# Optimization experiments

Hardware: AMD Instinct MI355X
Metric: run time of the kernel (lower is better)

## Reference

```python
"""One inference step of a 2-layer YOCO-style hybrid decoder trunk (prompt group + sample group, shared weights).

Layer pattern (DEPTH=2): layer 0 = chunked causal gMLP token mixer + ConvFFN + per-layer embedding;
shared K/V (RMSNorm + one K/V projection + partial rotary on K) is computed once from the stream after layer 0;
layer 1 = sliding-window (128) grouped-query attention with learned per-head sinks reading that shared K/V
+ ConvFFN + per-layer embedding; final RMSNorm.

Inputs:
  x_prompt (BATCH, SEQ, D_MODEL), x_sample (DEC_BATCH, DEC_SEQ, D_MODEL)
  state_ffn_conv (DEPTH, DEC_BATCH, CONV_W-1, D_FF): last up-projected gate rows of each layer's ConvFFN
  cache_k_win, cache_v_win (DEC_BATCH, WINDOW, N_KV_HEADS, HEAD_DIM): shared K/V of positions PAST_LEN-WINDOW..PAST_LEN-1 (K already rotated)
  p_prompt (DEPTH, BATCH, SEQ, PLE_DIM), p_sample (DEPTH, DEC_BATCH, DEC_SEQ, PLE_DIM)
  weights (see setup_inputs)
Output tuple:
  y_prompt (BATCH, SEQ, D_MODEL)
  y_sample (DEC_BATCH, DEC_SEQ, D_MODEL)
  new_gm_v_sample (N_A_LAYERS, DEC_BATCH, DEC_SEQ, GM_HALF): normalised v rows of the open gMLP chunk
  new_conv_prompt (DEPTH, BATCH, CONV_W-1, D_FF)
  new_conv_sample (DEPTH, DEC_BATCH, CONV_W-1, D_FF)
  new_k_prompt, new_v_prompt (BATCH, WINDOW, N_KV_HEADS, HEAD_DIM): last WINDOW shared K/V rows
  new_k_sample, new_v_sample (DEC_BATCH, DEC_SEQ, N_KV_HEADS, HEAD_DIM): shared K/V rows of the new tokens
"""
import jax, jax.numpy as jnp
from jax import lax

D_MODEL = 1024
BATCH = 4
SEQ = 8192
DEPTH = 2
DEC_BATCH = 128
DEC_SEQ = 4
PAST_LEN = 16384

N_A_LAYERS = DEPTH // 2
N_B_LAYERS = DEPTH - N_A_LAYERS
CHUNK = 128
GM_HALF = 2 * D_MODEL
GM_GROUPS = 8
GM_GROUP_DIM = GM_HALF // GM_GROUPS
HEAD_DIM = 64
N_HEADS = D_MODEL // HEAD_DIM
N_KV_HEADS = N_HEADS // 8
Q_PER_KV = N_HEADS // N_KV_HEADS
WINDOW = 128
ROT_DIM = HEAD_DIM // 4
ROPE_THETA = 500000.0
D_FF = 2816
CONV_W = 3
PLE_DIM = 256
EPS = 1e-6
NEG_INF = -1e30


def rmsnorm(x, w):
    xf = x.astype(jnp.float32)
    y = xf * lax.rsqrt(jnp.mean(xf * xf, axis=-1, keepdims=True) + EPS)
    return (y * w.astype(jnp.float32)).astype(x.dtype)


def partial_rope(x, pos):
    half = ROT_DIM // 2
    inv_freq = ROPE_THETA ** (-jnp.arange(half, dtype=jnp.float32) / half)
    ang = pos.astype(jnp.float32)[:, None] * inv_freq[None, :]
    cos = jnp.cos(ang)[None, :, None, :].astype(x.dtype)
    sin = jnp.sin(ang)[None, :, None, :].astype(x.dtype)
    x1 = x[..., :half]
    x2 = x[..., half:ROT_DIM]
    return jnp.concatenate([x1 * cos - x2 * sin, x2 * cos + x1 * sin, x[..., ROT_DIM:]], axis=-1)


def chunk_gmlp(h, w_in, v_norm, w_s, b_s, w_out, chunk_len):
    B, T, _ = h.shape
    z = jax.nn.gelu(h @ w_in)
    u, v = z[..., :GM_HALF], z[..., GM_HALF:]
    v = rmsnorm(v, v_norm)
    n = T // chunk_len
    L = chunk_len
    causal = jnp.tril(jnp.ones((L, L), dtype=bool))
    ws = jnp.where(causal[None], w_s[:, :L, :L], 0).astype(v.dtype)
    vb = v.reshape(B, n, L, GM_GROUPS, GM_GROUP_DIM)
    mixed = jnp.einsum('gts,bnsgc->bntgc', ws, vb) + b_s[:, :L].T[None, None, :, :, None].astype(v.dtype)
    out = u * mixed.reshape(B, T, GM_HALF)
    return out @ w_out, v


def conv_ffn(h, conv_state, w_gate, w_up, conv_w, conv_b, w_down):
    T = h.shape[1]
    g = h @ w_gate
    gp = jnp.concatenate([conv_state.astype(g.dtype), g], axis=1)
    conv = conv_b.astype(g.dtype)
    for k in range(CONV_W):
        conv = conv + gp[:, k:k + T] * conv_w[k]
    act = jax.nn.gelu(conv) * (h @ w_up)
    return act @ w_down, gp[:, T:]


def band_attention(q, k, v, sinks, k_past, v_past):
    B, T = q.shape[0], q.shape[1]
    if k_past is None:
        nb = T // WINDOW
        lq = WINDOW
        pad = jnp.zeros((B, WINDOW, N_KV_HEADS, HEAD_DIM), k.dtype)
        kp = jnp.concatenate([pad, k], axis=1).reshape(B, nb + 1, WINDOW, N_KV_HEADS, HEAD_DIM)
        vp = jnp.concatenate([pad, v], axis=1).reshape(B, nb + 1, WINDOW, N_KV_HEADS, HEAD_DIM)
        kb = jnp.concatenate([kp[:, :-1], kp[:, 1:]], axis=2)
        vb = jnp.concatenate([vp[:, :-1], vp[:, 1:]], axis=2)
        block_ok = (jnp.arange(nb)[:, None, None] > 0) | (jnp.arange(2 * WINDOW)[None, None, :] >= WINDOW)
    else:
        nb = 1
        lq = T
        kb = jnp.concatenate([k_past.astype(k.dtype), k], axis=1)[:, None]
        vb = jnp.concatenate([v_past.astype(v.dtype), v], axis=1)[:, None]
        block_ok = jnp.ones((1, 1, WINDOW + T), dtype=bool)
    lk = WINDOW + lq
    qi = jnp.arange(lq)[:, None]
    sj = jnp.arange(lk)[None, :]
    mask = ((sj > qi) & (sj <= qi + WINDOW))[None] & block_ok
    qb = q.reshape(B, nb, lq, N_KV_HEADS, Q_PER_KV, HEAD_DIM)
    s = jnp.einsum('bnqkgd,bnskd->bnkgqs', qb, kb, preferred_element_type=jnp.float32) * (HEAD_DIM ** -0.5)
    s = jnp.where(mask[None, :, None, None], s, NEG_INF)
    sink = jnp.broadcast_to(sinks.astype(jnp.float32).reshape(1, 1, N_KV_HEADS, Q_PER_KV, 1, 1), s.shape[:-1] + (1,))
    p = jax.nn.softmax(jnp.concatenate([s, sink], axis=-1), axis=-1)[..., :-1].astype(vb.dtype)
    o = jnp.einsum('bnkgqs,bnskd->bnqkgd', p, vb)
    return o.reshape(B, T, N_HEADS * HEAD_DIM)


def setup_inputs(seed: int = 0) -> dict:
    key = jax.random.key(seed)
    ks = jax.random.split(key, 32)

    def nrm(k, shape, scale=1.0):
        return jax.random.normal(k, shape, jnp.float32) * scale

    def gain(k, shape):
        return 1.0 + 0.05 * jax.random.normal(k, shape, jnp.float32)

    kv_dim = N_KV_HEADS * HEAD_DIM
    return {
        "x_prompt": nrm(ks[0], (BATCH, SEQ, D_MODEL)),
        "x_sample": nrm(ks[1], (DEC_BATCH, DEC_SEQ, D_MODEL)),
        "state_ffn_conv": nrm(ks[2], (DEPTH, DEC_BATCH, CONV_W - 1, D_FF)),
        "cache_k_win": nrm(ks[3], (DEC_BATCH, WINDOW, N_KV_HEADS, HEAD_DIM)),
        "cache_v_win": nrm(ks[4], (DEC_BATCH, WINDOW, N_KV_HEADS, HEAD_DIM)),
        "p_prompt": nrm(ks[5], (DEPTH, BATCH, SEQ, PLE_DIM)),
        "p_sample": nrm(ks[6], (DEPTH, DEC_BATCH, DEC_SEQ, PLE_DIM)),
        "norm_mix": gain(ks[7], (DEPTH, D_MODEL)),
        "gm_w_in": nrm(ks[8], (N_A_LAYERS, D_MODEL, 2 * GM_HALF), D_MODEL ** -0.5),
        "gm_v_norm": gain(ks[9], (N_A_LAYERS, GM_HALF)),
        "gm_w_s": nrm(ks[10], (N_A_LAYERS, GM_GROUPS, CHUNK, CHUNK), CHUNK ** -0.5),
        "gm_b_s": 1.0 + 0.1 * nrm(ks[11], (N_A_LAYERS, GM_GROUPS, CHUNK)),
        "gm_w_out": nrm(ks[12], (N_A_LAYERS, GM_HALF, D_MODEL), GM_HALF ** -0.5),
        "kv_norm": gain(ks[13], (D_MODEL,)),
        "w_kv": nrm(ks[14], (D_MODEL, 2 * kv_dim), D_MODEL ** -0.5),
        "w_q": nrm(ks[15], (N_B_LAYERS, D_MODEL, N_HEADS * HEAD_DIM), D_MODEL ** -0.5),
        "attn_sinks": nrm(ks[16], (N_B_LAYERS, N_HEADS), 0.5),
        "w_o": nrm(ks[17], (N_B_LAYERS, N_HEADS * HEAD_DIM, D_MODEL), (N_HEADS * HEAD_DIM) ** -0.5),
        "norm_ffn": gain(ks[18], (DEPTH, D_MODEL)),
        "ffn_w_gate": nrm(ks[19], (DEPTH, D_MODEL, D_FF), D_MODEL ** -0.5),
        "ffn_w_up": nrm(ks[20], (DEPTH, D_MODEL, D_FF), D_MODEL ** -0.5),
        "ffn_conv_w": nrm(ks[21], (DEPTH, CONV_W, D_FF), CONV_W ** -0.5),
        "ffn_conv_b": nrm(ks[22], (DEPTH, D_FF), 0.02),
        "ffn_w_down": nrm(ks[23], (DEPTH, D_FF, D_MODEL), D_FF ** -0.5),
        "ple_norm": gain(ks[24], (DEPTH, D_MODEL)),
        "ple_w_gate": nrm(ks[25], (DEPTH, D_MODEL, D_MODEL), D_MODEL ** -0.5),
        "ple_w_proj": nrm(ks[26], (DEPTH, PLE_DIM, D_MODEL), PLE_DIM ** -0.5),
        "final_norm": gain(ks[27], (D_MODEL,)),
    }


def reference(x_prompt, x_sample, state_ffn_conv, cache_k_win, cache_v_win, p_prompt, p_sample,
              norm_mix, gm_w_in, gm_v_norm, gm_w_s, gm_b_s, gm_w_out, kv_norm, w_kv, w_q, attn_sinks, w_o,
              norm_ffn, ffn_w_gate, ffn_w_up, ffn_conv_w, ffn_conv_b, ffn_w_down,
              ple_norm, ple_w_gate, ple_w_proj, final_norm):
    kv_dim = N_KV_HEADS * HEAD_DIM

    def shared_kv(x, pos):
        B, T, _ = x.shape
        kv = rmsnorm(x, kv_norm) @ w_kv
        k = partial_rope(kv[..., :kv_dim].reshape(B, T, N_KV_HEADS, HEAD_DIM), pos)
        v = kv[..., kv_dim:].reshape(B, T, N_KV_HEADS, HEAD_DIM)
        return k, v

    def trunk(x, p, conv_state, k_past, v_past, pos, chunk_len):
        B, T, _ = x.shape
        gm_v, new_conv = [], []
        k = v = None
        for i in range(DEPTH):
            h = rmsnorm(x, norm_mix[i])
            if i < N_A_LAYERS:
                mix, v_rows = chunk_gmlp(h, gm_w_in[i], gm_v_norm[i], gm_w_s[i], gm_b_s[i], gm_w_out[i], chunk_len)
                gm_v.append(v_rows)
            else:
                j = i - N_A_LAYERS
                q = partial_rope((h @ w_q[j]).reshape(B, T, N_HEADS, HEAD_DIM), pos)
                mix = band_attention(q, k, v, attn_sinks[j], k_past, v_past) @ w_o[j]
            x = x + mix
            h = rmsnorm(x, norm_ffn[i])
            ffn, cs = conv_ffn(h, conv_state[i], ffn_w_gate[i], ffn_w_up[i], ffn_conv_w[i], ffn_conv_b[i], ffn_w_down[i])
            new_conv.append(cs)
            x = x + ffn
            gate = jax.nn.sigmoid(rmsnorm(x, ple_norm[i]) @ ple_w_gate[i])
            x = x + (p[i] @ ple_w_proj[i]) * gate
            if i == N_A_LAYERS - 1:
                k, v = shared_kv(x, pos)
        return rmsnorm(x, final_norm), gm_v, new_conv, k, v

    zero_conv = jnp.zeros((DEPTH, x_prompt.shape[0], CONV_W - 1, D_FF), x_prompt.dtype)
    pos_prompt = jnp.arange(SEQ, dtype=jnp.int32)
    pos_sample = PAST_LEN + jnp.arange(DEC_SEQ, dtype=jnp.int32)

    y_prompt, _, conv_p, k_p, v_p = trunk(x_prompt, p_prompt, zero_conv, None, None, pos_prompt, CHUNK)
    y_sample, gm_s, conv_s, k_s, v_s = trunk(x_sample, p_sample, state_ffn_conv, cache_k_win, cache_v_win,
                                             pos_sample, DEC_SEQ)

    new_gm_v_sample = jnp.stack(gm_s, axis=0)
    new_conv_prompt = jnp.stack(conv_p, axis=0)
    new_conv_sample = jnp.stack(conv_s, axis=0)
    new_k_prompt = k_p[:, -WINDOW:]
    new_v_prompt = v_p[:, -WINDOW:]
    return (y_prompt, y_sample, new_gm_v_sample, new_conv_prompt, new_conv_sample,
            new_k_prompt, new_v_prompt, k_s, v_s)
```

## Files before the change

### kernel.hip

```cpp
#include <hip/hip_runtime.h>
#include <hip/hip_cooperative_groups.h>
#include <cstdio>
#include <cstdint>
namespace cg = cooperative_groups;

#define LAS __attribute__((address_space(3)))
typedef unsigned short bf16_t;
typedef short bf16x8 __attribute__((ext_vector_type(8)));
typedef float f32x4 __attribute__((ext_vector_type(4)));
typedef float f32x2 __attribute__((ext_vector_type(2)));
typedef unsigned u32x4 __attribute__((ext_vector_type(4)));
typedef unsigned u32x2 __attribute__((ext_vector_type(2)));

constexpr int DM = 1024, SEQ = 8192, MP = 32768, MS = 512, MT = MP + MS;
constexpr int GH = 2048, DFF = 2816, PLE = 256, KVD = 128;
constexpr float EPS = 1e-6f;
constexpr float LOG2E = 1.4426950408889634f;

constexpr size_t MiB = 1u << 20;
constexpr size_t WS_ROPE = 1 * MiB;
constexpr size_t WS_WTRIL = 2 * MiB;
constexpr size_t WS_SSA = 3 * MiB;
constexpr size_t WS_SSB = 6 * MiB;
constexpr size_t WS_VSS = 9 * MiB;
constexpr size_t WS_HG = 14 * MiB;
constexpr size_t WS_C0 = 25 * MiB;
constexpr size_t WS_U0 = 36 * MiB;
constexpr size_t WS_KB = 47 * MiB;
constexpr size_t WS_VB = 56 * MiB;
constexpr size_t WS_WIN = 66 * MiB;
constexpr size_t WS_WOUT = 74 * MiB;
constexpr size_t WS_WGU0 = 78 * MiB;
constexpr size_t WS_WD0 = 100 * MiB;
constexpr size_t WS_WPG0 = 111 * MiB;
constexpr size_t WS_WPP0 = 115 * MiB;
constexpr size_t WS_WQKV = 116 * MiB;
constexpr size_t WS_WO = 119 * MiB;
constexpr size_t WS_XBA = 121 * MiB;
constexpr size_t WS_PB = 186 * MiB;
constexpr size_t WS_Z = 219 * MiB;
constexpr size_t WS_END = 479 * MiB;

constexpr size_t O_Y = 0, O_GMV = 34078720, O_NCP = 35127296, O_NCS = 35172352, O_NKP = 36614144, O_NVP = 36679680, O_KS = 36745216, O_VS = 36810752;

__device__ __forceinline__ unsigned cvt_pk_bf16(float lo, float hi) { unsigned r; asm volatile("v_cvt_pk_bf16_f32 %0, %1, %2" : "=v"(r) : "v"(lo), "v"(hi)); return r; }
__device__ __forceinline__ float bf2f(unsigned h) { return __uint_as_float(h << 16); }
__device__ __forceinline__ u32x2 pack4(f32x4 v) { u32x2 w; w.x = cvt_pk_bf16(v[0], v[1]); w.y = cvt_pk_bf16(v[2], v[3]); return w; }
__device__ __forceinline__ f32x4 unpack4(u32x2 w) { return (f32x4){bf2f(w.x & 0xffffu), bf2f(w.x >> 16), bf2f(w.y & 0xffffu), bf2f(w.y >> 16)}; }
__device__ __forceinline__ float gelu1(float x) {
    const float z = x * (0.7978845608f + 0.0356774081f * x * x);
    const float e = __builtin_amdgcn_exp2f(-2.0f * LOG2E * z);
    return x * __builtin_amdgcn_rcpf(1.0f + e);
}
__device__ __forceinline__ f32x4 gelu4(f32x4 v) { return (f32x4){gelu1(v[0]), gelu1(v[1]), gelu1(v[2]), gelu1(v[3])}; }
__device__ __forceinline__ float sigmoid1(float x) { return __builtin_amdgcn_rcpf(1.0f + __builtin_amdgcn_exp2f(-LOG2E * x)); }
__device__ __forceinline__ float dot4(f32x4 v) { return (v[0] * v[0] + v[1] * v[1]) + (v[2] * v[2] + v[3] * v[3]); }
__device__ __forceinline__ float rstd16(const float* ss, int row) { return __builtin_amdgcn_rsqf(ss[row] * (1.0f / 1024.0f) + EPS); }
#define EPI_FENCE() asm volatile("" ::: "memory")
__device__ __forceinline__ int opaque_tid(int wave0) { int l; asm volatile("v_mbcnt_lo_u32_b32 %0, -1, 0\n\tv_mbcnt_hi_u32_b32 %0, -1, %0" : "=v"(l)); return wave0 * 64 + l; }
__device__ __forceinline__ f32x4 shfl4(f32x4 v, int src) { return (f32x4){__shfl(v[0], src), __shfl(v[1], src), __shfl(v[2], src), __shfl(v[3], src)}; }
__device__ __forceinline__ float wave_sum(float v) {
#pragma unroll
    for (int o = 1; o < 64; o <<= 1) v += __shfl_xor(v, o);
    return v;
}

namespace pg8 {
constexpr int BM = 256, BK = 64, HALF = 128, HTB = HALF * BK * 2, STAGE_BYTES = 8 * HTB, NXCD = 8, WGM = 8;
__host__ __device__ __forceinline__ int lds_byte(int r, int c) { const int st = (r >> 4) * 2 + (c >> 5), rr = r & 15, cc = c & 31, ob = rr * 64 + cc * 2; return st * 1024 + (ob ^ (((ob >> 9) & 1) << 5)); }
__host__ __device__ __forceinline__ void stage_rc(int b, int& R, int& C) { const int st = b / 1024, sb = b % 1024, swz = sb ^ (((sb >> 9) & 1) << 5); R = (st >> 1) * 16 + swz / 64; C = (st & 1) * 32 + (swz % 64) / 2; }

struct Unit { int pm, pn; };
struct Gemm { const bf16_t* A; const bf16_t* Bt; int M, N, K, lda; };

struct StaticOrder {
    int nM, nN, nwg, G, c;
    __device__ void init(int M, int N, int G_, int c_) { nM = M / BM; nN = N / BM; nwg = nM * nN; G = G_; c = c_; }
    __device__ bool next(int i, Unit& u) const {
        const long L = (long)i * G + c; if (L >= nwg) return false;
        int wgid = (int)L; { const int q = nwg / NXCD, r = nwg % NXCD, xcd = wgid % NXCD, off = wgid / NXCD; wgid = (xcd < r ? xcd * (q + 1) : r * (q + 1) + (xcd - r) * q) + off; }
        const int nig = WGM * nN, gid = wgid / nig, fm = gid * WGM, gsz = (nM - fm) < WGM ? (nM - fm) : WGM;
        u.pm = fm + ((wgid % nig) % gsz); u.pn = (wgid % nig) / gsz; return true;
    }
};

template <class Epi, bool ALIGN_EPI = true, bool SP2 = true>
__device__ __forceinline__ void gemm_phase(LAS unsigned char* lds, const Gemm g, const StaticOrder& S_in, const Epi& E, int wave0) {
    StaticOrder S = S_in; asm volatile("" : "+s"(S.c));
    const int tid = opaque_tid(wave0), wid = __builtin_amdgcn_readfirstlane(tid >> 6), lane = tid & 63, wr = wid >> 2, wc = wid & 3, fr = lane & 15, fq = lane >> 4;
    const int K = g.K, nt = K / BK;
    unsigned voffA[2], voffB[2];
#pragma unroll
    for (int i = 0; i < 2; ++i) { int R, C; stage_rc(tid * 16 + i * 8192, R, C);
        voffA[i] = (unsigned)(R * g.lda + C) * 2u; voffB[i] = (unsigned)(R * K + C) * 2u; }
    const size_t kstep = (size_t)(BK * 2);
    const size_t hstepA = (size_t)HALF * g.lda * 2, hstepB = (size_t)HALF * K * 2;
    const size_t tstepA = 2 * hstepA, tstepB = 2 * hstepB;
    const unsigned ldsw = (unsigned)wid * 1024u;
    const int aoff = lds_byte(wr * 64 + fr, fq * 8), boff = lds_byte(wc * 32 + fr, fq * 8);
#define PG8_SA(b, h) (((b) * 2 + (h)) * HTB)
#define PG8_SB(b, h) ((4 + (b) * 2 + (h)) * HTB)
#define PG8_STAGE(bufoff, gbase, voff) do { _Pragma("unroll") for (int _i = 0; _i < 2; ++_i) \
        __builtin_amdgcn_global_load_lds((const unsigned*)((const char*)(gbase) + (voff)[_i]), (LAS unsigned*)(lds + (bufoff) + ldsw + _i * 8192), 16, 0, 0); } while (0)
#define PG8_LDA(dst, b, h) do { _Pragma("unroll") for (int m = 0; m < 4; ++m) _Pragma("unroll") for (int k = 0; k < 2; ++k) dst[m][k] = *(const LAS bf16x8*)(lds + PG8_SA(b, h) + aoff + m * 2048 + k * 1024); } while (0)
#define PG8_LDB(dst, b, h) do { _Pragma("unroll") for (int n = 0; n < 2; ++n) _Pragma("unroll") for (int k = 0; k < 2; ++k) dst[n][k] = *(const LAS bf16x8*)(lds + PG8_SB(b, h) + boff + n * 2048 + k * 1024); } while (0)
#define PG8_MMA(ai, bj, At, Bt) do { __builtin_amdgcn_s_setprio(1); _Pragma("unroll") for (int m = 0; m < 4; ++m) _Pragma("unroll") for (int n = 0; n < 2; ++n) _Pragma("unroll") for (int k = 0; k < 2; ++k) \
        acc[ai][bj][m][n] = __builtin_amdgcn_mfma_f32_16x16x32_bf16(Bt[n][k], At[m][k], acc[ai][bj][m][n], 0, 0, 0); __builtin_amdgcn_s_setprio(0); } while (0)
#define PG8_WAIT_V(n) asm volatile("s_waitcnt vmcnt(" #n ")" ::: "memory")
#define PG8_WAIT_L(n) asm volatile("s_waitcnt lgkmcnt(" #n ")" ::: "memory")
#define PG8_BAR __builtin_amdgcn_s_barrier()
#define PG8_SCHED __builtin_amdgcn_sched_barrier(0)
    Unit cur, nxt; int ui = 0;
    if (!S.next(0, cur)) return;
    f32x4 acc[2][2][4][2];
#pragma unroll
    for (int a = 0; a < 2; ++a)
#pragma unroll
        for (int b = 0; b < 2; ++b)
#pragma unroll
            for (int m = 0; m < 4; ++m)
#pragma unroll
                for (int n = 0; n < 2; ++n) acc[a][b][m][n] = (f32x4){0.f, 0.f, 0.f, 0.f};
    bf16x8 At[4][2], B0[2][2], B1[2][2];
    const char* cA = (const char*)g.A + (size_t)cur.pm * tstepA; const char* cB = (const char*)g.Bt + (size_t)cur.pn * tstepB;
    if constexpr (SP2) {
        PG8_STAGE(PG8_SB(0, 0), cB, voffB); PG8_STAGE(PG8_SB(0, 1), cB + hstepB, voffB); PG8_STAGE(PG8_SA(0, 0), cA, voffA); PG8_STAGE(PG8_SA(0, 1), cA + hstepA, voffA);
        if (wr == 1) PG8_BAR;
        PG8_WAIT_V(2); PG8_BAR;
        PG8_STAGE(PG8_SB(1, 0), cB + kstep, voffB); PG8_STAGE(PG8_SA(1, 0), cA + kstep, voffA); PG8_STAGE(PG8_SB(1, 1), cB + hstepB + kstep, voffB);
        PG8_WAIT_V(6); PG8_BAR;
    } else {
        PG8_STAGE(PG8_SB(0, 0), cB, voffB); PG8_STAGE(PG8_SA(0, 0), cA, voffA); PG8_STAGE(PG8_SB(0, 1), cB + hstepB, voffB); PG8_STAGE(PG8_SA(0, 1), cA + hstepA, voffA);
        if (wr == 1) PG8_BAR;
        PG8_WAIT_V(4); PG8_BAR;
        PG8_STAGE(PG8_SB(1, 0), cB + kstep, voffB); PG8_STAGE(PG8_SA(1, 0), cA + kstep, voffA); PG8_STAGE(PG8_SB(1, 1), cB + hstepB + kstep, voffB);
        PG8_WAIT_V(6); PG8_BAR;
    }
    for (;;) {
        const bool has_next = S.next(ui + 1, nxt);
        const char* nA = has_next ? (const char*)g.A + (size_t)nxt.pm * tstepA : cA; const char* nB = has_next ? (const char*)g.Bt + (size_t)nxt.pn * tstepB : cB;
        for (int t = 0; t < nt; t += 2) {
            const bool last = (t == nt - 2);
            const char* a1 = cA + (size_t)(t + 1) * kstep;
            const char* a2 = last ? nA : cA + (size_t)(t + 2) * kstep; const char* b2 = last ? nB : cB + (size_t)(t + 2) * kstep;
            const char* a3 = a2 + kstep; const char* b3 = b2 + kstep;
            if constexpr (SP2) {
            PG8_LDB(B0, 0, 0); PG8_LDB(B1, 0, 1); PG8_SCHED; PG8_LDA(At, 0, 0); PG8_STAGE(PG8_SA(1, 1), a1 + hstepA, voffA);
            PG8_WAIT_V(8); PG8_WAIT_L(0); PG8_BAR; PG8_MMA(0, 0, At, B0); PG8_MMA(0, 1, At, B1); PG8_BAR; PG8_SCHED;
            PG8_LDA(At, 0, 1); PG8_STAGE(PG8_SB(0, 0), b2, voffB); PG8_STAGE(PG8_SB(0, 1), b2 + hstepB, voffB); PG8_STAGE(PG8_SA(0, 0), a2, voffA);
            PG8_WAIT_V(8); PG8_WAIT_L(0); PG8_BAR; PG8_MMA(1, 0, At, B0); PG8_MMA(1, 1, At, B1); PG8_BAR; PG8_SCHED;
            PG8_LDB(B0, 1, 0); PG8_LDB(B1, 1, 1); PG8_SCHED; PG8_LDA(At, 1, 0); PG8_STAGE(PG8_SA(0, 1), a2 + hstepA, voffA);
            PG8_WAIT_V(8); PG8_WAIT_L(0); PG8_BAR; PG8_MMA(0, 0, At, B0); PG8_MMA(0, 1, At, B1); PG8_BAR; PG8_SCHED;
            PG8_LDA(At, 1, 1); PG8_STAGE(PG8_SB(1, 0), b3, voffB); PG8_STAGE(PG8_SB(1, 1), b3 + hstepB, voffB); PG8_STAGE(PG8_SA(1, 0), a3, voffA);
            PG8_WAIT_V(8); PG8_WAIT_L(0); PG8_BAR; PG8_MMA(1, 0, At, B0); PG8_MMA(1, 1, At, B1); PG8_BAR; PG8_SCHED;
            } else {
            PG8_LDB(B0, 0, 0); PG8_SCHED; PG8_LDA(At, 0, 0); PG8_STAGE(PG8_SA(1, 1), a1 + hstepA, voffA);
            PG8_WAIT_L(8); PG8_BAR; PG8_WAIT_L(0); PG8_MMA(0, 0, At, B0); PG8_BAR; PG8_SCHED;
// ... 314 lines not shown
        __syncthreads();
        bf16x8 vf[4][2];
#pragma unroll
        for (int ks = 0; ks < 4; ++ks)
#pragma unroll
            for (int nt = 0; nt < 2; ++nt)
#pragma unroll
                for (int j = 0; j < 8; ++j) vf[ks][nt][j] = (short)Vs[(32 * ks + 8 * fq + j) * 264 + 32 * wave + 16 * nt + fr];
#pragma unroll
        for (int mt = 0; mt < 8; ++mt) {
            f32x4 a2[2] = {(f32x4){0.f, 0.f, 0.f, 0.f}, (f32x4){0.f, 0.f, 0.f, 0.f}};
#pragma unroll
            for (int ks = 0; ks < 4; ++ks) if (32 * ks <= 16 * mt + 15) {
                const bf16x8 wf = *(const bf16x8*)(WTR + (size_t)(g * 128 + 16 * mt + fr) * 128 + 32 * ks + 8 * fq);
#pragma unroll
                for (int nt = 0; nt < 2; ++nt) a2[nt] = __builtin_amdgcn_mfma_f32_16x16x32_bf16(vf[ks][nt], wf, a2[nt], 0, 0, 0);
            }
            const int t = 16 * mt + fr; const float bias = P.gm_b_s[g * 128 + t];
#pragma unroll
            for (int nt = 0; nt < 2; ++nt) { bf16_t* zp = Z + (size_t)(row0 + t) * 4096 + 256 * g + 32 * wave + 16 * nt + 4 * fq;
                const f32x4 uu = unpack4(*(const u32x2*)zp); *(u32x2*)zp = pack4(uu * (a2[nt] + bias)); }
        }
        __syncthreads();
    }
    float* gmv = P.out + O_GMV;
    for (int b = blockIdx.x; b < 128; b += G) {
        const int row0 = MP + 4 * b;
        if (tid < 4) rsb[tid] = __builtin_amdgcn_rsqf(VSS[row0 + tid] * (1.0f / 2048.0f) + EPS);
        __syncthreads();
        const int c = 4 * tid, g = c >> 8;
        const f32x4 vw = *(const f32x4*)(P.gm_v_norm + c);
        f32x4 v[4];
#pragma unroll
        for (int s = 0; s < 4; ++s) { v[s] = unpack4(*(const u32x2*)(Z + (size_t)(row0 + s) * 4096 + 2048 + c)) * rsb[s] * vw; *(f32x4*)(gmv + (size_t)(4 * b + s) * GH + c) = v[s]; }
#pragma unroll
        for (int t = 0; t < 4; ++t) { const float bias = P.gm_b_s[g * 128 + t]; f32x4 mx = (f32x4){bias, bias, bias, bias};
#pragma unroll
            for (int s = 0; s <= t; ++s) mx = mx + v[s] * P.gm_w_s[(g * 128 + t) * 128 + s];
            bf16_t* zp = Z + (size_t)(row0 + t) * 4096 + c; *(u32x2*)zp = pack4(unpack4(*(const u32x2*)zp) * mx); }
        __syncthreads();
    }
}

__device__ __forceinline__ void fixup_phase(const Params& P, int L, int G, int wave0) {
    unsigned char* ws = P.ws;
    const f32x4* HG = (const f32x4*)(ws + WS_HG); const f32x4* C0 = (const f32x4*)(ws + WS_C0); const f32x4* U0 = (const f32x4*)(ws + WS_U0);
    bf16_t* ACT = (bf16_t*)(ws + WS_Z);
    const f32x4* cw = (const f32x4*)(P.conv_w + (size_t)L * 3 * DFF);
    const int gt = blockIdx.x * 512 + opaque_tid(wave0), NGT = G * 512;
    for (int idx = gt; idx < 1024 * 704; idx += NGT) {
        const int gj = idx / 704, c4 = idx % 704, grp = gj >> 1, j = gj & 1, r = 64 * grp + j;
        f32x4 conv = C0[idx]; const f32x4 up = U0[idx];
        if ((grp & 127) != 0) { const f32x4 h0 = HG[(size_t)((grp - 1) * 2) * 704 + c4], h1 = HG[(size_t)((grp - 1) * 2 + 1) * 704 + c4]; const f32x4 w0 = cw[c4], w1 = cw[704 + c4];
            conv = conv + (j == 0 ? (w0 * h0 + w1 * h1) : (w0 * h1)); }
        *(u32x2*)(ACT + (size_t)r * DFF + 4 * c4) = pack4(gelu4(conv) * up);
    }
    for (int i = gt; i < MT; i += NGT) { ((float*)(ws + WS_SSA))[i] = 0.f; ((float*)(ws + WS_SSB))[i] = 0.f; }
    f32x4* ncp = (f32x4*)(P.out + O_NCP + (size_t)L * 4 * 2 * DFF);
    for (int idx = gt; idx < 8 * 704; idx += NGT) { const int bj = idx / 704, c4 = idx % 704, b = bj >> 1, j = bj & 1; ncp[idx] = HG[(size_t)((128 * b + 127) * 2 + j) * 704 + c4]; }
}

__device__ __forceinline__ void attn_phase(const Params& P, LAS unsigned char* lds, int G, int wave0) {
    const int tid = opaque_tid(wave0), lane = tid & 63, wave = tid >> 6, fr = lane & 15, fq = lane >> 4;
    unsigned char* ws = P.ws;
    bf16_t* Q = (bf16_t*)(ws + WS_Z + 195 * MiB); const bf16_t* KB = (const bf16_t*)(ws + WS_KB); const bf16_t* VB = (const bf16_t*)(ws + WS_VB);
    LAS bf16_t* Ks = (LAS bf16_t*)lds;
    LAS bf16_t* VTs = (LAS bf16_t*)(lds + 256 * 72 * 2);
    for (int i = blockIdx.x * 512 + tid; i < MT; i += G * 512) ((float*)(ws + WS_SSB))[i] = 0.f;
    for (int unit = blockIdx.x; unit < 768; unit += G) {
        const bool samp = unit >= 512;
        const int kvh = unit & 1;
        int b, qb;
        if (!samp) { b = unit >> 7; qb = (unit >> 1) & 63; } else { b = (unit - 512) >> 1; qb = 1; }
#pragma unroll
        for (int j = 0; j < 4; ++j) {
            const int idx = tid + 512 * j, r = idx >> 3, c8 = (idx & 7) * 8;
            u32x4 kv = (u32x4){0u, 0u, 0u, 0u}, vv = (u32x4){0u, 0u, 0u, 0u};
            if (!samp) { const int t = 128 * (qb - 1) + r; if (t >= 0) { const size_t go = (size_t)(b * SEQ + t) * KVD + kvh * 64 + c8; kv = *(const u32x4*)(KB + go); vv = *(const u32x4*)(VB + go); } }
            else if (r < 128) { const size_t go = ((size_t)(b * 128 + r) * 2 + kvh) * 64 + c8;
                const f32x4 k0 = *(const f32x4*)(P.cache_k + go), k1 = *(const f32x4*)(P.cache_k + go + 4), v0 = *(const f32x4*)(P.cache_v + go), v1 = *(const f32x4*)(P.cache_v + go + 4);
                kv = (u32x4){cvt_pk_bf16(k0[0], k0[1]), cvt_pk_bf16(k0[2], k0[3]), cvt_pk_bf16(k1[0], k1[1]), cvt_pk_bf16(k1[2], k1[3])};
                vv = (u32x4){cvt_pk_bf16(v0[0], v0[1]), cvt_pk_bf16(v0[2], v0[3]), cvt_pk_bf16(v1[0], v1[1]), cvt_pk_bf16(v1[2], v1[3])}; }
            else if (r < 132) { const size_t go = (size_t)(MP + 4 * b + (r - 128)) * KVD + kvh * 64 + c8; kv = *(const u32x4*)(KB + go); vv = *(const u32x4*)(VB + go); }
            *(LAS u32x4*)(Ks + r * 72 + c8) = kv;
            const int sp = r & 31, kk = (r & ~31) + 8 * ((sp & 15) >> 2) + 4 * (sp >> 4) + (sp & 3);
            LAS bf16_t* vt = VTs + c8 * 264 + kk;
            vt[0 * 264] = (bf16_t)(vv.x & 0xffffu); vt[1 * 264] = (bf16_t)(vv.x >> 16); vt[2 * 264] = (bf16_t)(vv.y & 0xffffu); vt[3 * 264] = (bf16_t)(vv.y >> 16);
            vt[4 * 264] = (bf16_t)(vv.z & 0xffffu); vt[5 * 264] = (bf16_t)(vv.z >> 16); vt[6 * 264] = (bf16_t)(vv.w & 0xffffu); vt[7 * 264] = (bf16_t)(vv.w >> 16);
        }
        __syncthreads();
        const int h = kvh * 8 + wave; const float sink = P.sinks[h];
        const int nrt = samp ? 1 : 8;
        for (int rt = 0; rt < nrt; ++rt) {
            const int rowq = samp ? (MP + 4 * b + (fr & 3)) : (b * SEQ + qb * 128 + rt * 16 + fr);
            const int qi = samp ? fr : 16 * rt + fr;
            const int kt0 = samp ? 0 : (rt & ~1);
            bf16x8 qf[2];
#pragma unroll
            for (int k = 0; k < 2; ++k) qf[k] = *(const bf16x8*)(Q + (size_t)rowq * 1024 + h * 64 + 32 * k + 8 * fq);
            f32x4 S[10];
#pragma unroll
            for (int i = 0; i < 10; ++i) { f32x4 a = (f32x4){0.f, 0.f, 0.f, 0.f};
#pragma unroll
                for (int k = 0; k < 2; ++k) { const bf16x8 kf = *(const LAS bf16x8*)(Ks + (16 * (kt0 + i) + fr) * 72 + 32 * k + 8 * fq); a = __builtin_amdgcn_mfma_f32_16x16x32_bf16(kf, qf[k], a, 0, 0, 0); }
                S[i] = a; }
            float mx = sink;
#pragma unroll
            for (int i = 0; i < 10; ++i)
#pragma unroll
                for (int j = 0; j < 4; ++j) { const int kw = 16 * (kt0 + i) + 4 * fq + j;
                    const bool vis = (kw > qi) && (kw <= qi + 128) && (samp ? (kw < 132) : (qb > 0 || kw >= 128));
                    const float sv = vis ? S[i][j] : -1e30f; S[i][j] = sv; mx = fmaxf(mx, sv); }
            mx = fmaxf(mx, __shfl_xor(mx, 16)); mx = fmaxf(mx, __shfl_xor(mx, 32));
            float sum = 0.f;
#pragma unroll
            for (int i = 0; i < 10; ++i)
#pragma unroll
                for (int j = 0; j < 4; ++j) { const float e = __builtin_amdgcn_exp2f((S[i][j] - mx) * LOG2E); S[i][j] = e; sum += e; }
            sum += __shfl_xor(sum, 16); sum += __shfl_xor(sum, 32);
            const float inv = 1.0f / (sum + __builtin_amdgcn_exp2f((sink - mx) * LOG2E));
            f32x4 o[4] = {(f32x4){0.f, 0.f, 0.f, 0.f}, (f32x4){0.f, 0.f, 0.f, 0.f}, (f32x4){0.f, 0.f, 0.f, 0.f}, (f32x4){0.f, 0.f, 0.f, 0.f}};
#pragma unroll
            for (int i = 0; i < 5; ++i) {
                const f32x4 p0 = S[2 * i] * inv, p1 = S[2 * i + 1] * inv;
                const u32x4 pw = (u32x4){cvt_pk_bf16(p0[0], p0[1]), cvt_pk_bf16(p0[2], p0[3]), cvt_pk_bf16(p1[0], p1[1]), cvt_pk_bf16(p1[2], p1[3])};
                const bf16x8 pf = __builtin_bit_cast(bf16x8, pw);
#pragma unroll
                for (int dt = 0; dt < 4; ++dt) { const bf16x8 vfr = *(const LAS bf16x8*)(VTs + (16 * dt + fr) * 264 + 32 * ((kt0 >> 1) + i) + 8 * fq); o[dt] = __builtin_amdgcn_mfma_f32_16x16x32_bf16(vfr, pf, o[dt], 0, 0, 0); }
            }
            if (!samp || fr < 4) {
#pragma unroll
                for (int dt = 0; dt < 4; ++dt) *(u32x2*)(Q + (size_t)rowq * 1024 + h * 64 + 16 * dt + 4 * fq) = pack4(o[dt]);
            }
        }
        __syncthreads();
    }
}

__device__ __forceinline__ void final_phase(const Params& P, int G, int wave0) {
    const int tid = opaque_tid(wave0), lane = tid & 63, wave = tid >> 6;
    const float* SSB = (const float*)(P.ws + WS_SSB);
    const int gw = blockIdx.x * 8 + wave, NGW = G * 8;
    f32x4 w[4];
#pragma unroll
    for (int j = 0; j < 4; ++j) w[j] = *((const f32x4*)P.final_norm + lane + 64 * j);
    for (int m = gw; m < MT; m += NGW) {
        const float rs = rstd16(SSB, m);
        f32x4* xr = (f32x4*)(P.out + (size_t)m * DM);
#pragma unroll
        for (int j = 0; j < 4; ++j) xr[lane + 64 * j] = xr[lane + 64 * j] * rs * w[j];
    }
}

constexpr int LDS_BYTES = 147456;
__global__ void __launch_bounds__(512, 2) yoco_fwd(Params P) {
    extern __shared__ __attribute__((aligned(16))) unsigned char lds_raw[];
    LAS unsigned char* lds = (LAS unsigned char*)lds_raw;
    cg::grid_group grid = cg::this_grid();
    constexpr int G = 256;
    const int wave0 = __builtin_amdgcn_readfirstlane((int)threadIdx.x >> 6);
    unsigned char* ws = P.ws;
    float* X = P.out;
    bf16_t* XBA = (bf16_t*)(ws + WS_XBA); bf16_t* Z = (bf16_t*)(ws + WS_Z); bf16_t* XBB = (bf16_t*)(ws + WS_Z + 130 * MiB); bf16_t* QO = (bf16_t*)(ws + WS_Z + 195 * MiB);
    float* PR = (float*)(ws + WS_Z); float* SSA = (float*)(ws + WS_SSA); float* SSB = (float*)(ws + WS_SSB);

#ifndef PHM
#define PHM 0xffff
#endif
    if (PHM & 1) prologue(P, lds, G, wave0);
    grid.sync();
#pragma unroll 1
    for (int L = 0; L < 2; ++L) {
        pg8::StaticOrder S;
        if (L == 0) {
            { pg8::Gemm g{XBA, (const bf16_t*)(ws + WS_WIN), MT, 4096, 1024, 1024}; S.init(MT, 4096, G, blockIdx.x);
              EpiGm E{SSA, Z, (float*)(ws + WS_VSS)}; if (PHM & 2) pg8::gemm_phase<EpiGm>(lds, g, S, E, wave0); }
            grid.sync();
            if (PHM & 4) gating_phase(P, lds, G, wave0);
            grid.sync();
        } else {
            { pg8::Gemm g{XBB, (const bf16_t*)(ws + WS_WQKV), MT, 1280, 1024, 1024}; S.init(MT, 1280, G, blockIdx.x);
              EpiQKV E{SSB, (const float*)(ws + WS_ROPE), QO, (bf16_t*)(ws + WS_KB), (bf16_t*)(ws + WS_VB), P.out}; if (PHM & 8) pg8::gemm_phase<EpiQKV>(lds, g, S, E, wave0); }
            grid.sync();
            if (PHM & 16) attn_phase(P, lds, G, wave0);
            grid.sync();
        }
        { pg8::Gemm g{L == 0 ? Z : QO, (const bf16_t*)(ws + (L == 0 ? WS_WOUT : WS_WO)), MT, 1024, L == 0 ? 2048 : 1024, L == 0 ? 4096 : 1024}; S.init(MT, 1024, G, blockIdx.x);
          EpiRes E{X, XBA, SSB}; if (PHM & 32) pg8::gemm_phase<EpiRes>(lds, g, S, E, wave0); }
        grid.sync();
        { pg8::Gemm g{XBA, (const bf16_t*)(ws + WS_WGU0 + (size_t)L * 11 * MiB), MT, 2 * DFF, 1024, 1024}; S.init(MT, 2 * DFF, G, blockIdx.x);
          EpiGU E{SSB, Z, P.conv_w + (size_t)L * 3 * DFF, P.conv_b + (size_t)L * DFF, (float*)(ws + WS_HG), (float*)(ws + WS_C0), (float*)(ws + WS_U0),
                  P.state + (size_t)L * 128 * 2 * DFF, P.out + O_NCS + (size_t)L * 128 * 2 * DFF};
          if (PHM & 64) pg8::gemm_phase<EpiGU>(lds, g, S, E, wave0); }
        grid.sync();
        if (PHM & 128) fixup_phase(P, L, G, wave0);
        grid.sync();
        { pg8::Gemm g{Z, (const bf16_t*)(ws + WS_WD0 + (size_t)L * 5632 * 1024), MT, 1024, DFF, DFF}; S.init(MT, 1024, G, blockIdx.x);
          EpiRes E{X, XBA, SSA}; if (PHM & 256) pg8::gemm_phase<EpiRes>(lds, g, S, E, wave0); }
        grid.sync();
        { pg8::Gemm g{(const bf16_t*)(ws + WS_PB) + (size_t)L * MT * PLE, (const bf16_t*)(ws + WS_WPP0 + (size_t)L * 512 * 1024), MT, 1024, 256, 256}; S.init(MT, 1024, G, blockIdx.x);
          EpiF32 E{PR}; if (PHM & 512) pg8::gemm_phase<EpiF32>(lds, g, S, E, wave0); }
        { pg8::Gemm g{XBA, (const bf16_t*)(ws + WS_WPG0 + (size_t)L * 2 * MiB), MT, 1024, 1024, 1024}; S.init(MT, 1024, G, blockIdx.x);
          EpiPle E{SSA, PR, X, XBB, SSB}; if (PHM & 1024) pg8::gemm_phase<EpiPle>(lds, g, S, E, wave0); }
        grid.sync();
    }
    if (PHM & 2048) final_phase(P, G, wave0);
}

extern "C" void kernel_launch(void* const* d_in, const int* in_sizes, int n_in, void* d_out, int out_size, void* d_ws, size_t ws_size, hipStream_t stream) {
    static int grid = 0;
    if (grid == 0) {
        if (n_in != 28 || ws_size < WS_END) { fprintf(stderr, "kernel_launch: unexpected n_in %d / ws_size %zu\n", n_in, ws_size); grid = -1; return; }
        int dev = 0, cus = 0, per_cu = 0;
        hipGetDevice(&dev); hipDeviceGetAttribute(&cus, hipDeviceAttributeMultiprocessorCount, dev);
        hipFuncSetAttribute((const void*)yoco_fwd, hipFuncAttributeMaxDynamicSharedMemorySize, LDS_BYTES);
        hipOccupancyMaxActiveBlocksPerMultiprocessor(&per_cu, (const void*)yoco_fwd, 512, LDS_BYTES);
        if (per_cu < 1) { fprintf(stderr, "kernel_launch: occupancy query says %d blocks/CU\n", per_cu); per_cu = 1; }
        (void)hipGetLastError();
        if (cus < 256) { fprintf(stderr, "kernel_launch: needs 256 CUs, device has %d\n", cus); grid = -1; return; }
        grid = 256;
    }
    if (grid < 0) return;
    Params p{};
    const float** pp = (const float**)&p;
    for (int i = 0; i < 28; ++i) pp[i] = (const float*)d_in[i];
    p.out = (float*)d_out; p.ws = (unsigned char*)d_ws;
    void* args[] = {&p};
    hipError_t e = hipLaunchCooperativeKernel((const void*)yoco_fwd, dim3(grid), dim3(512), args, LDS_BYTES, stream);
    if (e != hipSuccess) fprintf(stderr, "cooperative launch failed: %s (grid %d)\n", hipGetErrorString(e), grid);
}
```

Measured before the change: 3.525 ms.

## Replace cooperative grid.sync with hierarchical per-XCD atomic barrier

Swaps the cooperative-groups grid barriers between phases for a custom two-level barrier. Blocks first synchronise within their XCD, then one leader per XCD meets at a global counter, and the result is broadcast back through a per-XCD generation word. The aim is to cut the cost of many grid-wide syncs across all 256 blocks by reducing contention on a single counter. It adds a hipMemsetAsync of the barrier area before each launch, a spin timeout escape hatch, and a PROBE macro that doubles each barrier to measure its cost. The risks are correctness under memory-ordering corner cases, and the initial grid.sync after the prologue is kept as is.

```diff
diff --git a/kernel.hip b/kernel.hip
--- a/kernel.hip
+++ b/kernel.hip
@@ -3,6 +3,9 @@
 #include <cstdio>
 #include <cstdint>
 namespace cg = cooperative_groups;
+#ifndef PROBE
+#define PROBE 0
+#endif
 
 #define LAS __attribute__((address_space(3)))
 typedef unsigned short bf16_t;
@@ -623,13 +626,84 @@
     }
 }
 
+
+#define XB_TMO      128
+#define XB_XCNT(j)  (256  + 64 * (j))
+#define XB_XSUB(j)  (1280 + 64 * (j))
+#define XB_XGEN(j)  (2304 + 64 * (j))
+#define XB_TOP      3328
+#define XB_TOPGEN   3392
+#define XCD_BAR_WORDS 3456
+#define XB_SPIN_CAP (1u << 18)
+__device__ __forceinline__ unsigned xb_ld(unsigned* p)              { return __hip_atomic_load(p, __ATOMIC_RELAXED, __HIP_MEMORY_SCOPE_AGENT); }
+__device__ __forceinline__ unsigned xb_add(unsigned* p, unsigned v) { return __hip_atomic_fetch_add(p, v, __ATOMIC_RELAXED, __HIP_MEMORY_SCOPE_AGENT); }
+__device__ __forceinline__ unsigned xb_xcc_id() { return (unsigned)__builtin_amdgcn_s_getreg((3 << 11) | 20) & 0xFu; }
+#define XB_SPIN(cond, bar) do { unsigned _sp = 0; while (cond) { __builtin_amdgcn_s_sleep(1); \
+    if ((++_sp & 255u) == 0u) { if (xb_ld(&(bar)[XB_TMO])) break; if (_sp > XB_SPIN_CAP) { atomicAdd(&(bar)[XB_TMO], 1u); break; } } } } while (0)
+struct XcdBarrier { unsigned* bar; unsigned x; volatile LAS unsigned* st; };
+__device__ __forceinline__ XcdBarrier xcd_barrier_post(unsigned* bar, volatile LAS unsigned* st) {
+    XcdBarrier b; b.bar = bar; b.x = xb_xcc_id(); b.st = st;
+    if (threadIdx.x == 0) (void)xb_add(&bar[XB_XCNT(b.x)], 1u);
+    return b;
+}
+__device__ __forceinline__ void xcd_barrier_complete(unsigned* bar, unsigned x, unsigned& nloc, unsigned& nx) {
+    const unsigned G = gridDim.x * gridDim.y * gridDim.z;
+    unsigned sum, cnt, mine, sp = 0u;
+    for (;;) {
+        sum = 0u; cnt = 0u; mine = 0u;
+#pragma unroll
+        for (unsigned j = 0; j < 16; ++j) { const unsigned c = xb_ld(&bar[XB_XCNT(j)]); sum += c; cnt += (c > 0u) ? 1u : 0u; mine = (j == x) ? c : mine; }
+        if (sum == G) break;
+        __builtin_amdgcn_s_sleep(1);
+        if ((++sp & 255u) == 0u) { if (xb_ld(&bar[XB_TMO])) break; if (sp > XB_SPIN_CAP) { atomicAdd(&bar[XB_TMO], 1u); break; } }
+    }
+    nloc = mine > 0u ? mine : 1u; nx = cnt > 0u ? cnt : 1u;
+}
+__device__ __forceinline__ void xcd_barrier(const XcdBarrier& b) {
+    asm volatile("s_waitcnt vmcnt(0)" ::: "memory");
+    __syncthreads();
+    if (threadIdx.x == 0) {
+        unsigned* bar = b.bar;
+        __builtin_amdgcn_s_waitcnt(0);
+        unsigned nloc = b.st[0], nx = b.st[1];
+        if (nloc == 0u) { xcd_barrier_complete(bar, b.x, nloc, nx); b.st[0] = nloc; b.st[1] = nx; }
+        const unsigned old = xb_add(&bar[XB_XSUB(b.x)], 1u);
+        const unsigned gen = old / nloc;
+        if (old + 1u == (gen + 1u) * nloc) {
+            __builtin_amdgcn_fence(__ATOMIC_RELEASE, "agent");
+            asm volatile("s_waitcnt vmcnt(0)" ::: "memory");
+            const unsigned og = xb_add(&bar[XB_TOP], 1u);
+            const unsigned tg = og / nx;
+            if (og + 1u == (tg + 1u) * nx) xb_add(&bar[XB_TOPGEN], 1u);
+            else XB_SPIN(xb_ld(&bar[XB_TOPGEN]) == tg, bar);
+            __builtin_amdgcn_fence(__ATOMIC_ACQUIRE, "agent");
+            xb_add(&bar[XB_XGEN(b.x)], 1u);
+            asm volatile("s_waitcnt vmcnt(0)" ::: "memory");
+        } else {
+            XB_SPIN(xb_ld(&bar[XB_XGEN(b.x)]) == gen, bar);
+            __builtin_amdgcn_fence(__ATOMIC_ACQUIRE, "agent");
+            asm volatile("s_waitcnt vmcnt(0)" ::: "memory");
+        }
+    }
+    __syncthreads();
+}
+
 constexpr int LDS_BYTES = 147456;
 __global__ void __launch_bounds__(512, 2) yoco_fwd(Params P) {
     extern __shared__ __attribute__((aligned(16))) unsigned char lds_raw[];
     LAS unsigned char* lds = (LAS unsigned char*)lds_raw;
     cg::grid_group grid = cg::this_grid();
+#if PROBE == 1
+#define GSYNC() do { xcd_barrier(xbar); xcd_barrier(xbar); } while (0)
+#else
+#define GSYNC() xcd_barrier(xbar)
+#endif
     constexpr int G = 256;
     const int wave0 = __builtin_amdgcn_readfirstlane((int)threadIdx.x >> 6);
+    volatile LAS unsigned* xst = (volatile LAS unsigned*)(lds + 131072 + 512);
+    if (threadIdx.x < 2) xst[threadIdx.x] = 0u;
+    __syncthreads();
+    XcdBarrier xbar = xcd_barrier_post((unsigned*)P.ws + 4096, xst);
     unsigned char* ws = P.ws;
     float* X = P.out;
     bf16_t* XBA = (bf16_t*)(ws + WS_XBA); bf16_t* Z = (bf16_t*)(ws + WS_Z); bf16_t* XBB = (bf16_t*)(ws + WS_Z + 130 * MiB); bf16_t* QO = (bf16_t*)(ws + WS_Z + 195 * MiB);
@@ -646,34 +720,34 @@
         if (L == 0) {
             { pg8::Gemm g{XBA, (const bf16_t*)(ws + WS_WIN), MT, 4096, 1024, 1024}; S.init(MT, 4096, G, blockIdx.x);
               EpiGm E{SSA, Z, (float*)(ws + WS_VSS)}; if (PHM & 2) pg8::gemm_phase<EpiGm>(lds, g, S, E, wave0); }
-            grid.sync();
+            GSYNC();
             if (PHM & 4) gating_phase(P, lds, G, wave0);
-            grid.sync();
+            GSYNC();
         } else {
             { pg8::Gemm g{XBB, (const bf16_t*)(ws + WS_WQKV), MT, 1280, 1024, 1024}; S.init(MT, 1280, G, blockIdx.x);
               EpiQKV E{SSB, (const float*)(ws + WS_ROPE), QO, (bf16_t*)(ws + WS_KB), (bf16_t*)(ws + WS_VB), P.out}; if (PHM & 8) pg8::gemm_phase<EpiQKV>(lds, g, S, E, wave0); }
-            grid.sync();
+            GSYNC();
             if (PHM & 16) attn_phase(P, lds, G, wave0);
-            grid.sync();
+            GSYNC();
         }
         { pg8::Gemm g{L == 0 ? Z : QO, (const bf16_t*)(ws + (L == 0 ? WS_WOUT : WS_WO)), MT, 1024, L == 0 ? 2048 : 1024, L == 0 ? 4096 : 1024}; S.init(MT, 1024, G, blockIdx.x);
           EpiRes E{X, XBA, SSB}; if (PHM & 32) pg8::gemm_phase<EpiRes>(lds, g, S, E, wave0); }
-        grid.sync();
+        GSYNC();
         { pg8::Gemm g{XBA, (const bf16_t*)(ws + WS_WGU0 + (size_t)L * 11 * MiB), MT, 2 * DFF, 1024, 1024}; S.init(MT, 2 * DFF, G, blockIdx.x);
           EpiGU E{SSB, Z, P.conv_w + (size_t)L * 3 * DFF, P.conv_b + (size_t)L * DFF, (float*)(ws + WS_HG), (float*)(ws + WS_C0), (float*)(ws + WS_U0),
                   P.state + (size_t)L * 128 * 2 * DFF, P.out + O_NCS + (size_t)L * 128 * 2 * DFF};
           if (PHM & 64) pg8::gemm_phase<EpiGU>(lds, g, S, E, wave0); }
-        grid.sync();
+        GSYNC();
         if (PHM & 128) fixup_phase(P, L, G, wave0);
-        grid.sync();
+        GSYNC();
         { pg8::Gemm g{Z, (const bf16_t*)(ws + WS_WD0 + (size_t)L * 5632 * 1024), MT, 1024, DFF, DFF}; S.init(MT, 1024, G, blockIdx.x);
           EpiRes E{X, XBA, SSA}; if (PHM & 256) pg8::gemm_phase<EpiRes>(lds, g, S, E, wave0); }
-        grid.sync();
+        GSYNC();
         { pg8::Gemm g{(const bf16_t*)(ws + WS_PB) + (size_t)L * MT * PLE, (const bf16_t*)(ws + WS_WPP0 + (size_t)L * 512 * 1024), MT, 1024, 256, 256}; S.init(MT, 1024, G, blockIdx.x);
           EpiF32 E{PR}; if (PHM & 512) pg8::gemm_phase<EpiF32>(lds, g, S, E, wave0); }
         { pg8::Gemm g{XBA, (const bf16_t*)(ws + WS_WPG0 + (size_t)L * 2 * MiB), MT, 1024, 1024, 1024}; S.init(MT, 1024, G, blockIdx.x);
           EpiPle E{SSA, PR, X, XBB, SSB}; if (PHM & 1024) pg8::gemm_phase<EpiPle>(lds, g, S, E, wave0); }
-        grid.sync();
+        GSYNC();
     }
     if (PHM & 2048) final_phase(P, G, wave0);
 }
@@ -692,6 +766,7 @@
         grid = 256;
     }
     if (grid < 0) return;
+    if (hipMemsetAsync(d_ws, 0, 65536, stream) != hipSuccess) { fprintf(stderr, "kernel_launch: memset failed\n"); return; }
     Params p{};
     const float** pp = (const float**)&p;
     for (int i = 0; i < 28; ++i) pp[i] = (const float*)d_in[i];
```

Result: faster. 3.218 ms (-8.7%).
